# Kernel optimization log

Measured on AMD Instinct MI355X. Metric: run time of the kernel, lower is better.

## Reference

```python
"""Hybrid diffusion / flow-matching backbone: 4 layers over [context prefix | latent grid tokens].

Inputs:
  x      (BATCH, SEQ, D_MODEL)      noisy latent tokens, row = t // GRID_W, col = t % GRID_W
  c      (BATCH, D_MODEL)           per-sample conditioning (timestep + pooled condition)
  ctx    (BATCH, CTX_LEN, D_MODEL)  context tokens (un-noised prefix, no grid, no position)
  c_ctx  (D_MODEL,)                 learned constant modulation vector for context tokens
  plus all layer weights (see setup_inputs).
Output:
  (BATCH, SEQ, D_MODEL) latent residual stream after DEPTH layers.

Even layers: FNet-style 2-D Fourier mixing channel groups + grouped-query attention (QK-norm,
2-D axial rotary) as parallel head groups behind one combined input projection and one output
projection. Odd layers: bidirectional multi-scale retention in chunkwise-recurrent form.
Every layer is followed by a dense SwiGLU FFN. All sub-layers are adaLN-modulated.
"""
import jax
import jax.numpy as jnp
from jax import lax

D_MODEL = 2048
BATCH = 8
SEQ = 2048
DEPTH = 4

GRID_W = 64
CTX_LEN = 256
F32 = jnp.float32
EPS = 1e-6
ROPE_BASE = 10000.0
N_MOD = 6
N_EVEN = (DEPTH + 1) // 2
N_ODD = DEPTH // 2

FOURIER_GROUPS = 4
FOURIER_GROUP_DIM = D_MODEL // 16
FOURIER_DIM = FOURIER_GROUPS * FOURIER_GROUP_DIM
ATTN_HEAD_DIM = 128
ATTN_HEADS = (D_MODEL - FOURIER_DIM) // ATTN_HEAD_DIM
ATTN_KV_HEADS = 4
ATTN_GROUP = ATTN_HEADS // ATTN_KV_HEADS
ATTN_Q_BLOCK = 128
EVEN_IN_DIM = FOURIER_DIM + (ATTN_HEADS + 2 * ATTN_KV_HEADS) * ATTN_HEAD_DIM
EVEN_MIX_DIM = FOURIER_DIM + ATTN_HEADS * ATTN_HEAD_DIM

RET_HEADS = 8
RET_QK_DIM = D_MODEL // RET_HEADS
RET_V_DIM = 2 * RET_QK_DIM
RET_CHUNK = 128
ODD_IN_DIM = 2 * RET_HEADS * RET_QK_DIM + 2 * RET_HEADS * RET_V_DIM
ODD_MIX_DIM = RET_HEADS * RET_V_DIM

FFN_DIM = -(-8 * D_MODEL // 768) * 256


def rms_norm(x, eps=EPS):
    xf = x.astype(F32)
    return (xf * lax.rsqrt(jnp.mean(xf * xf, axis=-1, keepdims=True) + eps)).astype(x.dtype)


def modulate(x, shift, scale):
    return rms_norm(x) * (1.0 + scale) + shift


def grid_positions(n_tokens):
    rows = n_tokens // GRID_W
    row = jnp.repeat(jnp.arange(rows, dtype=jnp.int32), GRID_W)
    col = jnp.tile(jnp.arange(GRID_W, dtype=jnp.int32), rows)
    return row, col


def rope_1d(x, pos):
    dp = x.shape[-1]
    inv = ROPE_BASE ** (-jnp.arange(0, dp, 2, dtype=F32) / dp)
    ang = pos.astype(F32)[:, None] * inv[None, :]
    cos = jnp.cos(ang)[None, :, None, :]
    sin = jnp.sin(ang)[None, :, None, :]
    x1, x2 = jnp.split(x.astype(F32), 2, axis=-1)
    return jnp.concatenate([x1 * cos - x2 * sin, x2 * cos + x1 * sin], axis=-1).astype(x.dtype)


def axial_rope(x, row, col):
    half = x.shape[-1] // 2
    return jnp.concatenate([rope_1d(x[..., :half], row), rope_1d(x[..., half:], col)], axis=-1)


def head_rms_norm(x, gain):
    return rms_norm(x) * gain


def fourier_mix(u):
    b, t, _ = u.shape
    uf = u.astype(F32).reshape(b, t, FOURIER_GROUPS, FOURIER_GROUP_DIM)
    y = jnp.fft.fftn(uf, axes=(1, 3), norm='ortho').real
    return y.reshape(b, t, FOURIER_DIM).astype(u.dtype)


def softmax_attend(q, k, v):
    s = jnp.einsum('bqkgd,bskd->bkgqs', q.astype(F32), k.astype(F32)) * (ATTN_HEAD_DIM ** -0.5)
    p = jax.nn.softmax(s, axis=-1)
    return jnp.einsum('bkgqs,bskd->bqkgd', p, v.astype(F32)).astype(q.dtype)


def blocked_attend(q, k, v):
    b, t = q.shape[:2]
    nb = t // ATTN_Q_BLOCK
    qb = jnp.moveaxis(q.reshape(b, nb, ATTN_Q_BLOCK, *q.shape[2:]), 1, 0)
    ob = lax.map(lambda blk: softmax_attend(blk, k, v), qb)
    return jnp.moveaxis(ob, 0, 1).reshape(q.shape)


def split_even(p):
    b, t, _ = p.shape
    hq = ATTN_HEADS * ATTN_HEAD_DIM
    hkv = ATTN_KV_HEADS * ATTN_HEAD_DIM
    f, q, k, v = jnp.split(p, [FOURIER_DIM, FOURIER_DIM + hq, FOURIER_DIM + hq + hkv], axis=-1)
    return (f, q.reshape(b, t, ATTN_HEADS, ATTN_HEAD_DIM),
            k.reshape(b, t, ATTN_KV_HEADS, ATTN_HEAD_DIM),
            v.reshape(b, t, ATTN_KV_HEADS, ATTN_HEAD_DIM))


def group_heads(q):
    b, t = q.shape[:2]
    return q.reshape(b, t, ATTN_KV_HEADS, ATTN_GROUP, ATTN_HEAD_DIM)


def fourier_gqa_mixer(u_ctx, u_lat, w_in, w_out, q_gain, k_gain, need_ctx):
    b, n_lat, _ = u_lat.shape
    row, col = grid_positions(n_lat)
    f_c, q_c, k_c, v_c = split_even(u_ctx @ w_in)
    f_l, q_l, k_l, v_l = split_even(u_lat @ w_in)
    k_c = head_rms_norm(k_c, k_gain)
    k_l = axial_rope(head_rms_norm(k_l, k_gain), row, col)
    q_l = axial_rope(head_rms_norm(q_l, q_gain), row, col)
    k_all = jnp.concatenate([k_l, k_c], axis=1)
    v_all = jnp.concatenate([v_l, v_c], axis=1)
    a_l = blocked_attend(group_heads(q_l), k_all, v_all).reshape(b, n_lat, -1)
    o_l = jnp.concatenate([fourier_mix(f_l), a_l], axis=-1) @ w_out
    o_c = None
    if need_ctx:
        q_c = head_rms_norm(q_c, q_gain)
        a_c = softmax_attend(group_heads(q_c), k_c, v_c).reshape(b, u_ctx.shape[1], -1)
        o_c = jnp.concatenate([fourier_mix(f_c), a_c], axis=-1) @ w_out
    return o_c, o_l


def retention_scan(q, k, v, log_gamma, init_state, strict):
    b, h, t, _ = q.shape
    dv = v.shape[-1]
    n = t // RET_CHUNK
    idx = jnp.arange(RET_CHUNK, dtype=F32)
    diff = idx[:, None] - idx[None, :]
    lg = log_gamma.astype(F32)[:, None, None]
    mask = diff > 0 if strict else diff >= 0
    inner_decay = jnp.where(mask, jnp.exp(jnp.maximum(diff, 0.0) * lg), 0.0)
    q_decay = jnp.exp((idx + 1.0) * lg[:, :, 0])[..., None]
    k_decay = jnp.exp((RET_CHUNK - 1.0 - idx) * lg[:, :, 0])[..., None]
    chunk_decay = jnp.exp(RET_CHUNK * lg)

    def to_chunks(a):
        return jnp.moveaxis(a.reshape(b, h, n, RET_CHUNK, a.shape[-1]), 2, 0)

    def step(state, inp):
        qc, kc, vc = inp
        scores = jnp.einsum('bhid,bhjd->bhij', qc, kc) * inner_decay
        out = (jnp.einsum('bhij,bhje->bhie', scores, vc)
               + jnp.einsum('bhid,bhde->bhie', qc * q_decay, state))
        state = state * chunk_decay + jnp.einsum('bhjd,bhje->bhde', kc * k_decay, vc)
        return state, out

    final, out = lax.scan(step, init_state, (to_chunks(q), to_chunks(k), to_chunks(v)))
    return jnp.moveaxis(out, 0, 2).reshape(b, h, t, dv), final


def bidir_retention(q, k, v, lg_fwd, lg_bwd, init_fwd, init_bwd):
    o_f, s_f = retention_scan(q, k, v, lg_fwd, init_fwd, False)
    flip = lambda a: jnp.flip(a, axis=2)
    o_b, s_b = retention_scan(flip(q), flip(k), flip(v), lg_bwd, init_bwd, True)
    return o_f + flip(o_b), s_f, s_b


def split_odd(p):
    b, t, _ = p.shape
    dqk = RET_HEADS * RET_QK_DIM
    dvv = RET_HEADS * RET_V_DIM
    q, k, v, g = jnp.split(p, [dqk, 2 * dqk, 2 * dqk + dvv], axis=-1)
    return (q.reshape(b, t, RET_HEADS, RET_QK_DIM), k.reshape(b, t, RET_HEADS, RET_QK_DIM),
            v.reshape(b, t, RET_HEADS, RET_V_DIM), g)


def retention_mixer(u_ctx, u_lat, w_in, w_out, lg_fwd, lg_bwd, need_ctx):
    b, n_lat, _ = u_lat.shape
    row, col = grid_positions(n_lat)
    q_c, k_c, v_c, g_c = split_odd(u_ctx @ w_in)
    q_l, k_l, v_l, g_l = split_odd(u_lat @ w_in)
    q_l = axial_rope(q_l, row, col)
    k_l = axial_rope(k_l, row, col)
    bhtd = lambda a: jnp.swapaxes(a, 1, 2).astype(F32)
    k_scale = RET_QK_DIM ** -0.5
    zero = jnp.zeros((b, RET_HEADS, RET_QK_DIM, RET_V_DIM), F32)
    o_c, s_f, s_b = bidir_retention(bhtd(q_c), bhtd(k_c) * k_scale, bhtd(v_c), lg_fwd, lg_bwd, zero, zero)
    o_l, _, _ = bidir_retention(bhtd(q_l), bhtd(k_l) * k_scale, bhtd(v_l), lg_fwd, lg_bwd, s_f, s_b)

    def finish(o, g):
        t = o.shape[2]
        o = rms_norm(jnp.swapaxes(o, 1, 2)).reshape(b, t, ODD_MIX_DIM).astype(g.dtype)
        return (jax.nn.silu(g) * o) @ w_out

    out_l = finish(o_l, g_l)
    out_c = finish(o_c, g_c) if need_ctx else None
    return out_c, out_l


def swiglu(u, w_in, w_out):
    gate, up = jnp.split(u @ w_in, 2, axis=-1)
    return (jax.nn.silu(gate) * up) @ w_out


def setup_inputs(seed: int = 0) -> dict:
    key = jax.random.key(seed)
    ks = jax.random.split(key, 17)

    def dense(k, shape, fan_in):
        return jax.random.normal(k, shape, F32) * (fan_in ** -0.5)

    ret_base = jnp.log1p(-jnp.exp2(-5.0 - jnp.arange(RET_HEADS, dtype=F32)))
    return {
        'x': jax.random.normal(ks[0], (BATCH, SEQ, D_MODEL), F32),
        'c': jax.random.normal(ks[1], (BATCH, D_MODEL), F32),
        'ctx': jax.random.normal(ks[2], (BATCH, CTX_LEN, D_MODEL), F32),
        'c_ctx': jax.random.normal(ks[3], (D_MODEL,), F32),
        'w_mod': dense(ks[4], (DEPTH, D_MODEL, N_MOD * D_MODEL), D_MODEL),
        'b_mod': 0.01 * jax.random.normal(ks[5], (DEPTH, N_MOD * D_MODEL), F32),
        'w_in_even': dense(ks[6], (N_EVEN, D_MODEL, EVEN_IN_DIM), D_MODEL),
        'w_out_even': dense(ks[7], (N_EVEN, EVEN_MIX_DIM, D_MODEL), EVEN_MIX_DIM),
        'q_gain_even': 1.0 + 0.02 * jax.random.normal(ks[8], (N_EVEN, ATTN_HEAD_DIM), F32),
        'k_gain_even': 1.0 + 0.02 * jax.random.normal(ks[9], (N_EVEN, ATTN_HEAD_DIM), F32),
        'w_in_odd': dense(ks[10], (N_ODD, D_MODEL, ODD_IN_DIM), D_MODEL),
        'w_out_odd': dense(ks[11], (N_ODD, ODD_MIX_DIM, D_MODEL), ODD_MIX_DIM),
        'log_decay_fwd': ret_base[None] * (1.0 + 0.05 * jax.random.normal(ks[12], (N_ODD, RET_HEADS), F32)),
        'log_decay_bwd': ret_base[None] * (1.0 + 0.05 * jax.random.normal(ks[13], (N_ODD, RET_HEADS), F32)),
        'w_ffn_in': dense(ks[14], (DEPTH, D_MODEL, 2 * FFN_DIM), D_MODEL),
        'w_ffn_out': dense(ks[15], (DEPTH, FFN_DIM, D_MODEL), FFN_DIM),
    }


def reference(x, c, ctx, c_ctx, w_mod, b_mod, w_in_even, w_out_even, q_gain_even, k_gain_even,
              w_in_odd, w_out_odd, log_decay_fwd, log_decay_bwd, w_ffn_in, w_ffn_out):
    h_lat, h_ctx = x, ctx
    cond_lat = jax.nn.silu(c)
    cond_ctx = jax.nn.silu(c_ctx)[None]
    for i in range(DEPTH):
        need_ctx = i < DEPTH - 1
        mod_l = (cond_lat @ w_mod[i] + b_mod[i])[:, None, :]
        mod_c = (cond_ctx @ w_mod[i] + b_mod[i])[:, None, :]
        sh1, sc1, g1, sh2, sc2, g2 = jnp.split(mod_l, N_MOD, axis=-1)
        csh1, csc1, cg1, csh2, csc2, cg2 = jnp.split(mod_c, N_MOD, axis=-1)
        u_l = modulate(h_lat, sh1, sc1)
        u_c = modulate(h_ctx, csh1, csc1)
        j = i // 2
        if i % 2 == 0:
            o_c, o_l = fourier_gqa_mixer(u_c, u_l, w_in_even[j], w_out_even[j],
                                         q_gain_even[j], k_gain_even[j], need_ctx)
        else:
            o_c, o_l = retention_mixer(u_c, u_l, w_in_odd[j], w_out_odd[j],
                                       log_decay_fwd[j], log_decay_bwd[j], need_ctx)
        h_lat = h_lat + g1 * o_l
        h_lat = h_lat + g2 * swiglu(modulate(h_lat, sh2, sc2), w_ffn_in[i], w_ffn_out[i])
        if need_ctx:
            h_ctx = h_ctx + cg1 * o_c
            h_ctx = h_ctx + cg2 * swiglu(modulate(h_ctx, csh2, csc2), w_ffn_in[i], w_ffn_out[i])
    return h_lat
```

## Files before the change

### kernel.hip

```cpp
#include <hip/hip_runtime.h>
#include <cstdio>
#include <cstdint>
#include <cmath>
#ifndef WGM_SET
#define WGM_SET 8
#endif
namespace pg8 {
#define PG8_LAS __attribute__((address_space(3)))
typedef unsigned short bf16_t;
typedef short bf16x8 __attribute__((ext_vector_type(8)));
typedef float f32x4 __attribute__((ext_vector_type(4)));
typedef unsigned u32x4 __attribute__((ext_vector_type(4)));
constexpr int BM = 256, BK = 64, HALF = 128, HTB = HALF * BK * 2  , STAGE_BYTES = 8 * HTB, NXCD = 8, WGM = WGM_SET;

__host__ __device__ __forceinline__ int lds_byte(int r, int c) { const int st = (r >> 4) * 2 + (c >> 5), rr = r & 15, cc = c & 31, ob = rr * 64 + cc * 2; return st * 1024 + (ob ^ (((ob >> 9) & 1) << 5)); }
__host__ __device__ __forceinline__ void stage_rc(int b, int& R, int& C) { const int st = b / 1024, sb = b % 1024, swz = sb ^ (((sb >> 9) & 1) << 5); R = (st >> 1) * 16 + swz / 64; C = (st & 1) * 32 + (swz % 64) / 2; }
__host__ __device__ __forceinline__ int perm32(int rho) { const int n = rho >> 4, i = rho & 15; return 8 * (i >> 2) + 4 * n + (i & 3); }

struct Unit { int pm, pn, kt0, nkt, split; };
struct Gemm { const bf16_t* A; const bf16_t* Bt; int M, N, K; };

#ifndef WGM_WIDE
#define WGM_WIDE WGM
#endif
// ... 491 lines not shown
static_assert(WS_MIX + (size_t)MROWS * DM * 2 <= WS_END && WS_OB + (size_t)MROWS * OMIX * 2 <= WS_END && WS_P + (size_t)MROWS * OIN * 2 <= WS_R, "d_ws map");
constexpr int CW_TMO = 0, CW_CODE = 1, CW_BAR = 4096;
constexpr int RING_OFF = 0, RING_BYTES = 131072;
constexpr int LDSCTL_OFF = 158720, MISC_OFF = LDSCTL_OFF + 320;
constexpr int LDS_BYTES = 159744;
static_assert(MISC_OFF + 128 <= LDS_BYTES, "LDS map");

#define GAS __attribute__((address_space(1)))
#define LAS __attribute__((address_space(3)))
typedef unsigned short bf16;
typedef unsigned v4u __attribute__((ext_vector_type(4)));
typedef unsigned v2u __attribute__((ext_vector_type(2)));
typedef float f32x4 __attribute__((ext_vector_type(4)));
typedef short bf16x8 __attribute__((ext_vector_type(8)));
typedef short s16x4 __attribute__((ext_vector_type(4)));
typedef GAS unsigned gu32;
#define RLX_AGENT __ATOMIC_RELAXED, __HIP_MEMORY_SCOPE_AGENT
#define LDS_WAIT() asm volatile("s_waitcnt lgkmcnt(0)" ::: "memory")
#define VM_WAIT() asm volatile("s_waitcnt vmcnt(0)" ::: "memory")
typedef __bf16 bf16x2_t __attribute__((ext_vector_type(2)));
typedef float f32x2_t __attribute__((ext_vector_type(2)));
__device__ __forceinline__ unsigned pk2(float lo, float hi) { const f32x2_t v = {lo, hi}; const bf16x2_t b = __builtin_convertvector(v, bf16x2_t); return __builtin_bit_cast(unsigned, b); }
__device__ __forceinline__ float bflo(unsigned w) { return __uint_as_float(w << 16); }
__device__ __forceinline__ float bfhi(unsigned w) { return __uint_as_float(w & 0xffff0000u); }
__device__ __forceinline__ float silu(float g) { return g / (1.0f + __expf(-g)); }

#define XB_TMO      128
#define XB_XCNT(j)  (256  + 64 * (j))
#define XB_XSUB(j)  (1280 + 64 * (j))
#define XB_XGEN(j)  (2304 + 64 * (j))
#define XB_TOP      3328
#define XB_TOPGEN   3392
#define XCD_BAR_WORDS 3456
#define XB_SPIN_CAP (1u << 18)

__device__ __forceinline__ unsigned xb_ld(unsigned* p)              { return __hip_atomic_load(p, __ATOMIC_RELAXED, __HIP_MEMORY_SCOPE_AGENT); }
__device__ __forceinline__ unsigned xb_add(unsigned* p, unsigned v) { return __hip_atomic_fetch_add(p, v, __ATOMIC_RELAXED, __HIP_MEMORY_SCOPE_AGENT); }
__device__ __forceinline__ unsigned xb_xcc_id() { return (unsigned)__builtin_amdgcn_s_getreg((3 << 11) | 20) & 0xFu; }
#define XB_SPIN(cond, bar) do { unsigned _sp = 0; while (cond) { __builtin_amdgcn_s_sleep(1); \
    if ((++_sp & 255u) == 0u) { if (xb_ld(&(bar)[XB_TMO])) break; if (_sp > XB_SPIN_CAP) { atomicAdd(&(bar)[XB_TMO], 1u); break; } } } } while (0)

struct XcdBarrier {
    unsigned* bar; unsigned x;
    volatile LAS unsigned* st;
};

__device__ __forceinline__ XcdBarrier xcd_barrier_post(unsigned* bar, volatile LAS unsigned* st) {
    XcdBarrier b; b.bar = bar; b.x = xb_xcc_id(); b.st = st;
    if (threadIdx.x == 0) (void)xb_add(&bar[XB_XCNT(b.x)], 1u);
    return b;
}
__device__ __forceinline__ void xcd_barrier_complete(unsigned* bar, unsigned x, unsigned& nloc, unsigned& nx) {
    const unsigned G = gridDim.x * gridDim.y * gridDim.z;
    unsigned sum, cnt, mine, sp = 0u;
    for (;;) {
        sum = 0u; cnt = 0u; mine = 0u;
#pragma unroll
        for (unsigned j = 0; j < 16; ++j) { const unsigned c = xb_ld(&bar[XB_XCNT(j)]); sum += c; cnt += (c > 0u) ? 1u : 0u; mine = (j == x) ? c : mine; }
        if (sum == G) break;
        __builtin_amdgcn_s_sleep(1);
        if ((++sp & 255u) == 0u) { if (xb_ld(&bar[XB_TMO])) break; if (sp > XB_SPIN_CAP) { atomicAdd(&bar[XB_TMO], 1u); break; } }
    }
    nloc = mine > 0u ? mine : 1u; nx = cnt > 0u ? cnt : 1u;
}

__device__ __forceinline__ void xcd_barrier(const XcdBarrier& b) {
    asm volatile("s_waitcnt vmcnt(0)" ::: "memory");
    __syncthreads();
    if (threadIdx.x == 0) {
        unsigned* bar = b.bar;
        __builtin_amdgcn_s_waitcnt(0);
        unsigned nloc = b.st[0], nx = b.st[1];
        if (nloc == 0u) { xcd_barrier_complete(bar, b.x, nloc, nx); b.st[0] = nloc; b.st[1] = nx; }
        const unsigned old = xb_add(&bar[XB_XSUB(b.x)], 1u);
        const unsigned gen = old / nloc;
        if (old + 1u == (gen + 1u) * nloc) {
            __builtin_amdgcn_fence(__ATOMIC_RELEASE, "agent");
            asm volatile("s_waitcnt vmcnt(0)" ::: "memory");
            const unsigned og = xb_add(&bar[XB_TOP], 1u);
            const unsigned tg = og / nx;
            if (og + 1u == (tg + 1u) * nx) xb_add(&bar[XB_TOPGEN], 1u);
            else XB_SPIN(xb_ld(&bar[XB_TOPGEN]) == tg, bar);
            __builtin_amdgcn_fence(__ATOMIC_ACQUIRE, "agent");
            xb_add(&bar[XB_XGEN(b.x)], 1u);
            asm volatile("s_waitcnt vmcnt(0)" ::: "memory");
        } else {
            XB_SPIN(xb_ld(&bar[XB_XGEN(b.x)]) == gen, bar);
            __builtin_amdgcn_fence(__ATOMIC_ACQUIRE, "agent");
            asm volatile("s_waitcnt vmcnt(0)" ::: "memory");
        }
    }
    __syncthreads();
}

struct Args { const float* in[16]; float* out; unsigned char* ws; int ph_lo, ph_hi; };
static_assert(sizeof(Args) == 18 * 8 + 8, "Args has no padding");

struct Frame {
    LAS unsigned char* lds;
    volatile LAS unsigned* MISC;
    gu32* ctl;
    GAS unsigned char* ws;
    GAS float* out;
    int wave, vcu, G;
};
__device__ __forceinline__ int tid_opaque() { int t = threadIdx.x; asm volatile("" : "+v"(t)); return t; }
#define IN_X(F) ((const float*)(const GAS float*)A.in[0])
#define IN_C(F) ((const float*)(const GAS float*)A.in[1])
#define IN_CTX(F) ((const float*)(const GAS float*)A.in[2])
#define IN_CCTX(F) ((const float*)(const GAS float*)A.in[3])
#define IN_WMOD(F) ((const float*)(const GAS float*)A.in[4])
#define IN_BMOD(F) ((const float*)(const GAS float*)A.in[5])
#define IN_WINE(F) ((const float*)(const GAS float*)A.in[6])
#define IN_WOUTE(F) ((const float*)(const GAS float*)A.in[7])
#define IN_QG(F) ((const float*)(const GAS float*)A.in[8])
#define IN_KG(F) ((const float*)(const GAS float*)A.in[9])
#define IN_WINO(F) ((const float*)(const GAS float*)A.in[10])
#define IN_WOUTO(F) ((const float*)(const GAS float*)A.in[11])
#define IN_LDF(F) ((const float*)(const GAS float*)A.in[12])
#define IN_LDB(F) ((const float*)(const GAS float*)A.in[13])
#define IN_WFIN(F) ((const float*)(const GAS float*)A.in[14])
#define IN_WFOUT(F) ((const float*)(const GAS float*)A.in[15])
#define WSF(F, off) ((float*)((F).ws + (off)))
#define WSB(F, off) ((bf16*)((F).ws + (off)))
__device__ __forceinline__ float shx(float v, int k, int lane) { return __int_as_float(__builtin_amdgcn_ds_bpermute((lane ^ k) << 2, __float_as_int(v))); }
__device__ __forceinline__ float wave_sum(float v, int lane) {
#pragma unroll
    for (int o = 1; o < 64; o <<= 1) v += shx(v, o, lane);
    return v;
}
__device__ __forceinline__ void p0_transpose_item(const float* W, int K, int N, bf16* WT, int k0, int n0, int drow0, float scale, LAS float* scr, int lane) {
    const int kr = lane >> 4, c4 = (lane & 15) * 4;
    f32x4 v[16];
#pragma unroll
    for (int i = 0; i < 16; ++i) v[i] = *(const GAS f32x4*)(W + (size_t)(k0 + 4 * i + kr) * N + n0 + c4);
#pragma unroll
    for (int i = 0; i < 16; ++i) { LAS float* d = scr + (4 * i + kr) * 65 + c4; d[0] = v[i][0]; d[1] = v[i][1]; d[2] = v[i][2]; d[3] = v[i][3]; }
    LDS_WAIT(); asm volatile("" ::: "memory");
    const int c = lane & 7;
#pragma unroll
    for (int j = 0; j < 8; ++j) { const int n = (lane >> 3) + 8 * j; const LAS float* s = scr + (8 * c) * 65 + n;
        v4u o; o.x = pk2(s[0 * 65] * scale, s[1 * 65] * scale); o.y = pk2(s[2 * 65] * scale, s[3 * 65] * scale); o.z = pk2(s[4 * 65] * scale, s[5 * 65] * scale); o.w = pk2(s[6 * 65] * scale, s[7 * 65] * scale);
        *(GAS v4u*)(WT + (size_t)(drow0 + n) * K + k0 + 8 * c) = o; }
    LDS_WAIT(); asm volatile("" ::: "memory");
}
__device__ __forceinline__ void p0_conv(const float* W, bf16* WT, int K, int N, int kind, int r, LAS float* scr, int lane) {
    const int nbn = N / 64, per = (K / 64) * nbn, inst = r / per, rr = r - inst * per, kb = rr / nbn, nb = rr - kb * nbn, n0 = nb * 64;
    int drow0 = n0; float scale = 1.0f;
    if (kind == 2) { if (n0 >= 2048 && n0 < 4096) scale = 0.0625f;
        if (n0 < 4096) { const int d = n0 & 255, half = d >> 7, bj = (d >> 6) & 1; drow0 = (n0 & ~255) + 128 * bj + 64 * half; } }
    if (kind == 4) { const int bj = n0 >= FFN ? 1 : 0, hc = n0 - bj * FFN; drow0 = 256 * (hc >> 7) + 128 * bj + (hc & 127); }
    p0_transpose_item(W + (size_t)inst * K * N, K, N, WT + (size_t)inst * K * N, kb * 64, n0, drow0, scale, scr, lane);
}
#ifndef BUILD_SPLITTAB
#define BUILD_SPLITTAB 0
#endif
#ifndef PRO_GW
#define PRO_GW 3
#endif
__device__ __forceinline__ void ph_prologue(Frame& F, const Args& A) {
    const int tid = tid_opaque(), lane = tid & 63;
    constexpr int COND_BYTES = NSET * DM * 4;
    LAS float* cond = (LAS float*)(F.lds + RING_OFF);
    for (int i = tid; i < NSET * DM; i += NWAVES * 64) { const int s = i >> 11, k = i & 2047; const float v = (s < 8) ? IN_C(F)[s * DM + k] : IN_CCTX(F)[k]; cond[i] = v / (1.0f + expf(-v)); }
    LDS_WAIT(); __syncthreads();
    if (F.wave < PRO_GW) {
        for (int item = F.wave * F.G + F.vcu; item < 4 * 192; item += PRO_GW * F.G) {
            const int layer = item / 192, kk = lane >> 4, col = (item - layer * 192) * 64 + (lane & 15) * 4;
            const float* wp = IN_WMOD(F) + (size_t)layer * DM * MODW + (size_t)kk * MODW + col;
            f32x4 acc[NSET];
#pragma unroll
            for (int s = 0; s < NSET; ++s) acc[s] = (f32x4){0.f, 0.f, 0.f, 0.f};
            for (int k = 0; k < DM; k += 32) {
                f32x4 w[8];
#pragma unroll
                for (int u = 0; u < 8; ++u) w[u] = *(const GAS f32x4*)(wp + (size_t)(k + 4 * u) * MODW);
#pragma unroll
                for (int u = 0; u < 8; ++u)
#pragma unroll
                    for (int s = 0; s < NSET; ++s) acc[s] += w[u] * cond[s * DM + k + 4 * u + kk];
            }
#pragma unroll
            for (int s = 0; s < NSET; ++s)
#pragma unroll
                for (int x = 0; x < 4; ++x) { float t = acc[s][x]; t += shx(t, 16, lane); t += shx(t, 32, lane); acc[s][x] = t; }
            if (kk == 0) { const f32x4 bm = *(const GAS f32x4*)(IN_BMOD(F) + layer * MODW + col);
#pragma unroll
                for (int s = 0; s < NSET; ++s) *(GAS f32x4*)(WSF(F, WS_MOD) + (size_t)(layer * NSET + s) * MODW + col) = acc[s] + bm; }
        }
    } else {
        LAS float* scr = (LAS float*)(F.lds + RING_OFF + COND_BYTES + (F.wave - PRO_GW) * 16640);
        const int tw = (F.wave - PRO_GW) * F.G + F.vcu, NTW = (NWAVES - PRO_GW) * F.G;
        constexpr int I0 = 2 * 32 * 48, I1 = 2 * 32 * 32, I2 = 2 * 32 * 192, I3 = 2 * 64 * 32, I4 = 4 * 32 * 176, I5 = 4 * 88 * 32;
        for (int it = tw; it < I0 + I1 + I2 + I3 + I4 + I5; it += NTW) {
            int r = it;
            if (r < I0) { p0_conv(IN_WINE(F), WSB(F, WS_W_INE), DM, EIN, 0, r, scr, lane); continue; } r -= I0;
            if (r < I1) { p0_conv(IN_WOUTE(F), WSB(F, WS_W_OUTE), DM, DM, 1, r, scr, lane); continue; } r -= I1;
            if (r < I2) { p0_conv(IN_WINO(F), WSB(F, WS_W_INO), DM, OIN, 2, r, scr, lane); continue; } r -= I2;
            if (r < I3) { p0_conv(IN_WOUTO(F), WSB(F, WS_W_OUTO), OMIX, DM, 3, r, scr, lane); continue; } r -= I3;
            if (r < I4) { p0_conv(IN_WFIN(F), WSB(F, WS_W_FIN), DM, FFN2, 4, r, scr, lane); continue; } r -= I4;
            p0_conv(IN_WFOUT(F), WSB(F, WS_W_FOUT), FFN, DM, 5, r, scr, lane);
        }
    }
    const int gw = F.vcu * NWAVES + F.wave, NGW = F.G * NWAVES;
    if (BUILD_SPLITTAB && gw == 0) {
        pg8::StaticOrder so; so.init(MROWS, DM, F.G, 0); const int nfull = (so.nwg / F.G) * F.G; int* tab = (int*)(F.ws + WS_SPLITTAB);
        for (int e = lane; e < 576; e += 64) { int val = 0;
            for (int idx = nfull; idx < so.nwg; ++idx) { pg8::Unit u; so.map(idx, u); if (u.pm * 8 + u.pn == e) val = idx - nfull + 1; }
            tab[e] = val; }
    }
    const int gt = gw * 64 + lane, NGT = NGW * 64;
    for (int i = gt; i < 4096 * 256; i += NGT) {
        const int m = i >> 8, k0 = (i & 255) * 8, part = m >> 11, to = m & 2047; unsigned w[4];
#pragma unroll
        for (int u = 0; u < 4; ++u) { float s0, c0, s1, c1; sincospif((float)((to * (k0 + 2 * u)) & 2047) * (1.0f / 1024.0f), &s0, &c0); sincospif((float)((to * (k0 + 2 * u + 1)) & 2047) * (1.0f / 1024.0f), &s1, &c1);
            w[u] = pk2((part ? s0 : c0) * 0.022097086912079608f, (part ? s1 : c1) * 0.022097086912079608f); }
        *(GAS v4u*)(WSB(F, WS_WTL) + (size_t)m * 2048 + k0) = (v4u){w[0], w[1], w[2], w[3]};
    }
    for (int i = gt; i < 512 * 32; i += NGT) {
        const int m = i >> 5, k0 = (i & 31) * 8, part = m >> 8, to = m & 255; unsigned w[4];
#pragma unroll
        for (int u = 0; u < 4; ++u) { float s0, c0, s1, c1; sincospif((float)((to * (k0 + 2 * u)) & 255) * (1.0f / 128.0f), &s0, &c0); sincospif((float)((to * (k0 + 2 * u + 1)) & 255) * (1.0f / 128.0f), &s1, &c1);
            w[u] = pk2((part ? s0 : c0) * 0.0625f, (part ? s1 : c1) * 0.0625f); }
        *(GAS v4u*)(WSB(F, WS_WTC) + (size_t)m * 256 + k0) = (v4u){w[0], w[1], w[2], w[3]};
    }
    for (int i = gt; i < 512 * 128; i += NGT) {
        const int n = i >> 7, k0 = (i & 127) * 8, g = n >> 7, kq = n & 127, part = k0 >> 9, g2 = (k0 >> 7) & 3; unsigned w[4];
#pragma unroll
        for (int u = 0; u < 4; ++u) { float s0, c0, s1, c1; const int cc = (k0 & 127) + 2 * u; sincospif((float)((cc * kq) & 127) * (1.0f / 64.0f), &s0, &c0); sincospif((float)(((cc + 1) * kq) & 127) * (1.0f / 64.0f), &s1, &c1);
            const float a0 = (part ? -s0 : c0) * 0.08838834764831845f, a1 = (part ? -s1 : c1) * 0.08838834764831845f;
            w[u] = (g == g2) ? pk2(a0, a1) : 0u; }
        *(GAS v4u*)(WSB(F, WS_CB) + (size_t)n * 1024 + k0) = (v4u){w[0], w[1], w[2], w[3]};
    }
    for (int i = gt; i < 64 * 32; i += NGT) { const int pos = i >> 5, f = i & 31; const double inv = exp2(-(double)(2 * f) / 64.0 * 13.287712379549449), a = (double)pos * inv;
        WSF(F, WS_ROPE_E)[2 * i] = (float)cos(a); WSF(F, WS_ROPE_E)[2 * i + 1] = (float)sin(a); }
    for (int i = gt; i < 64 * 64; i += NGT) { const int pos = i >> 6, f = i & 63; const double inv = exp2(-(double)(2 * f) / 128.0 * 13.287712379549449), a = (double)pos * inv;
        WSF(F, WS_ROPE_O)[2 * i] = (float)cos(a); WSF(F, WS_ROPE_O)[2 * i + 1] = (float)sin(a); }
}
__device__ __forceinline__ void ph_modulate(Frame& F, const Args& A, int layer, int which, int skipctx, int merge, int from_x) {
    const int lane = tid_opaque() & 63;
    const int gw = F.vcu * NWAVES + F.wave, NGW = F.G * NWAVES, R = (MROWS + NGW - 1) / NGW;
    const int m0 = gw * R, m1 = (m0 + R < MROWS) ? m0 + R : MROWS;
    f32x4 sh[8], sc[8], v[8], vn[8]; int curset = -1;
#define MOD_SRC(m_, b_, t_) (from_x ? (const GAS f32x4*)((t_) >= SEQ ? IN_CTX(F) + (size_t)((b_) * CTXL + (t_) - SEQ) * DM : IN_X(F) + (size_t)((b_) * SEQ + (t_)) * DM) + lane : (const GAS f32x4*)(WSF(F, WS_H) + (size_t)(m_) * DM) + lane)
    if (m0 < MROWS) { const int b = m0 / TPB, t = m0 - b * TPB; const GAS f32x4* sr = MOD_SRC(m0, b, t);
#pragma unroll
        for (int j = 0; j < 8; ++j) vn[j] = sr[64 * j]; }
#pragma unroll 1
    for (int m = m0; m < m1; ++m) {
        const int b = m / TPB, t = m - b * TPB, isctx = t >= SEQ, set = isctx ? 8 : b;
#pragma unroll
        for (int j = 0; j < 8; ++j) v[j] = vn[j];
        if (m + 1 < m1) { const int b2 = (m + 1) / TPB, t2 = (m + 1) - b2 * TPB; const GAS f32x4* sr = MOD_SRC(m + 1, b2, t2);
#pragma unroll
            for (int j = 0; j < 8; ++j) vn[j] = sr[64 * j]; }
        if (skipctx && isctx) continue;
        if (set != curset) { curset = set; const float* shp = WSF(F, WS_MOD) + (size_t)(layer * NSET + set) * MODW + which * 3 * DM;
#pragma unroll
            for (int j = 0; j < 8; ++j) { sh[j] = *((const GAS f32x4*)shp + lane + 64 * j); sc[j] = *((const GAS f32x4*)(shp + DM) + lane + 64 * j) + 1.0f; } }
        if (merge) {
            GAS f32x4* hr = (GAS f32x4*)(WSF(F, WS_H) + (size_t)m * DM) + lane;
            const int pm = m >> 8; const int* tab = (const int*)(F.ws + WS_SPLITTAB) + pm * 8;
#pragma unroll
            for (int j = 0; j < 8; ++j) { const int sl = __builtin_amdgcn_readfirstlane(tab[j]);
                if (sl) { const GAS f32x4* dp = (const GAS f32x4*)(WSF(F, WS_DELTA) + (size_t)(sl - 1) * 4 * 65536 + (size_t)(m & 255) * 256) + lane;
                    const f32x4 d0 = dp[0], d1 = dp[16384], d2 = dp[32768], d3 = dp[49152];
                    v[j] = v[j] + ((d0 + d1) + (d2 + d3)); hr[64 * j] = v[j]; } }
        }
        float ss = 0.f;
#pragma unroll
        for (int j = 0; j < 8; ++j) { ss += (v[j][0] * v[j][0] + v[j][1] * v[j][1]) + (v[j][2] * v[j][2] + v[j][3] * v[j][3]); }
        const float rstd = 1.0f / sqrtf(wave_sum(ss, lane) * (1.0f / DM) + EPS);
        GAS v2u* o8 = (GAS v2u*)(WSB(F, WS_XN) + (size_t)m * DM) + lane;
#pragma unroll
        for (int j = 0; j < 8; ++j) { const f32x4 y = v[j] * rstd * sc[j] + sh[j]; o8[64 * j] = (v2u){pk2(y[0], y[1]), pk2(y[2], y[3])}; }
    }
#undef MOD_SRC
}
__device__ __forceinline__ void ph_qk_even(Frame& F, const Args& A, int j2) {
    const int gw = F.vcu * NWAVES + F.wave, NGW = F.G * NWAVES, l = tid_opaque() & 63;
    const float* qg = IN_QG(F) + j2 * 128 + (l & 15) * 8; const float* kg = IN_KG(F) + j2 * 128 + (l & 15) * 8;
    float gq[8], gk[8];
#pragma unroll
    for (int x = 0; x < 8; ++x) { gq[x] = qg[x]; gk[x] = kg[x]; }
    for (int m = gw; m < MROWS; m += NGW) {
        const int b = m / TPB, t = m - b * TPB, lat = t < SEQ;
        const int half = (l >> 3) & 1, pos = half ? (t & 63) : (t >> 6), isx2 = (l >> 2) & 1;
        f32x4 tb[4];
        if (lat) {
#pragma unroll
            for (int q = 0; q < 4; ++q) tb[q] = *(const GAS f32x4*)(WSF(F, WS_ROPE_E) + (size_t)(pos * 32 + (l & 3) * 8 + 2 * q) * 2);
        }
        GAS v4u* pr = (GAS v4u*)(WSB(F, WS_P) + (size_t)m * EIN + 512) + l;
#pragma unroll
        for (int j = 3; j < 4; ++j) {
            const v4u raw = pr[64 * j];
            float v[8] = {bflo(raw.x), bfhi(raw.x), bflo(raw.y), bfhi(raw.y), bflo(raw.z), bfhi(raw.z), bflo(raw.w), bfhi(raw.w)};
            float ss = 0.f;
#pragma unroll
            for (int x = 0; x < 8; ++x) ss += v[x] * v[x];
            ss += shx(ss, 1, l); ss += shx(ss, 2, l); ss += shx(ss, 4, l); ss += shx(ss, 8, l);
            const float rstd = 1.0f / sqrtf(ss * (1.0f / 128.0f) + EPS);
            const bool isq = (4 * j + (l >> 4)) < 12;
#pragma unroll
            for (int x = 0; x < 8; ++x) v[x] = v[x] * rstd * (isq ? gq[x] : gk[x]);
            if (lat) {
#pragma unroll
                for (int x = 0; x < 8; ++x) { const float p = shx(v[x], 4, l); const float cs = tb[x >> 1][(x & 1) * 2], sn = tb[x >> 1][(x & 1) * 2 + 1];
                    v[x] = isx2 ? (v[x] * cs + p * sn) : (v[x] * cs - p * sn); }
            }
            pr[64 * j] = (v4u){pk2(v[0], v[1]), pk2(v[2], v[3]), pk2(v[4], v[5]), pk2(v[6], v[7])};
        }
    }
    LAS bf16* scr = (LAS bf16*)(F.lds + RING_OFF + F.wave * 9216);
    for (int it = gw; it < NBATCH * 288; it += NGW) {
        const int b = it / 288, r = it - b * 288; int t0, c0, isc;
        if (r < 256) { isc = 0; t0 = (r >> 3) * 64; c0 = (r & 7) * 64; } else { isc = 1; t0 = ((r - 256) >> 3) * 64; c0 = ((r - 256) & 7) * 64; }
        const bf16* src = WSB(F, WS_P) + (size_t)(b * TPB + (isc ? SEQ : 0) + t0) * EIN + c0;
#pragma unroll
        for (int i = 0; i < 8; ++i) { const int rr = i * 8 + (l >> 3), ch = l & 7; const v4u val = *(const GAS v4u*)(src + (size_t)rr * EIN + ch * 8); *(LAS v4u*)(scr + rr * 72 + ch * 8) = val; }
        LDS_WAIT(); asm volatile("" ::: "memory");
        bf16* dst = isc ? WSB(F, WS_FTC) + (size_t)(b * 512 + c0) * CTXL + t0 : WSB(F, WS_FT) + (size_t)(b * 512 + c0) * SEQ + t0;
        const int ld = isc ? CTXL : SEQ;
#pragma unroll
        for (int i = 0; i < 8; ++i) { const int cc = i * 8 + (l >> 3), tc = (l & 7) * 8; const LAS bf16* s = scr + tc * 72 + cc;
            v4u o; o.x = (unsigned)s[0] | ((unsigned)s[72] << 16); o.y = (unsigned)s[144] | ((unsigned)s[216] << 16); o.z = (unsigned)s[288] | ((unsigned)s[360] << 16); o.w = (unsigned)s[432] | ((unsigned)s[504] << 16);
            *(GAS v4u*)(dst + (size_t)cc * ld + tc) = o; }
        LDS_WAIT(); asm volatile("" ::: "memory");
    }
}
__device__ __forceinline__ void ph_rope_odd(Frame& F) {
    const int gw = F.vcu * NWAVES + F.wave, NGW = F.G * NWAVES, l = tid_opaque() & 63;
    for (int m = gw; m < MROWS; m += NGW) {
        const int b = m / TPB, t = m - b * TPB;
        if (t >= SEQ) continue;
        const int half = (l >> 4) & 1, pos = half ? (t & 63) : (t >> 6), isx2 = (l >> 3) & 1;
        f32x4 tb[4];
#pragma unroll
        for (int q = 0; q < 4; ++q) tb[q] = *(const GAS f32x4*)(WSF(F, WS_ROPE_O) + (size_t)(pos * 64 + (l & 7) * 8 + 2 * q) * 2);
        GAS v4u* pr = (GAS v4u*)(WSB(F, WS_P) + (size_t)m * OIN) + l;
#pragma unroll
        for (int j = 0; j < 8; ++j) {
            const v4u raw = pr[64 * j];
            float v[8] = {bflo(raw.x), bfhi(raw.x), bflo(raw.y), bfhi(raw.y), bflo(raw.z), bfhi(raw.z), bflo(raw.w), bfhi(raw.w)};
#pragma unroll
            for (int x = 0; x < 8; ++x) { const float p = shx(v[x], 8, l); const float cs = tb[x >> 1][(x & 1) * 2], sn = tb[x >> 1][(x & 1) * 2 + 1];
                v[x] = isx2 ? (v[x] * cs + p * sn) : (v[x] * cs - p * sn); }
            pr[64 * j] = (v4u){pk2(v[0], v[1]), pk2(v[2], v[3]), pk2(v[4], v[5]), pk2(v[6], v[7])};
        }
    }
}
__device__ __forceinline__ void ph_comb(Frame& F, int skipctx, int dry = 0) {
    const int gw = F.vcu * NWAVES + F.wave, NGW = F.G * NWAVES, l = tid_opaque() & 63;
    for (int m = gw; m < MROWS; m += NGW) {
        const int b = m / TPB, t = m - b * TPB;
// ... 242 lines not shown
                    for (int et = 0; et < 8; ++et) O[et] = __builtin_amdgcn_mfma_f32_16x16x32_bf16(q0, sf[et], O[et], 0, 0, 0);
                    RET_SB();
                    if (s + 2 < 8) { q0 = RD_Q(s + 2);
#pragma unroll
                        for (int jt = 0; jt < 4; ++jt) k0[jt] = RD_K(jt, s + 2); }
#pragma unroll
                    for (int et = 0; et < 8; ++et) sf[et] = RD_ST(et, s + 1);
                    RET_SB();
#pragma unroll
                    for (int jt = 0; jt < 4; ++jt) sT[jt] = __builtin_amdgcn_mfma_f32_16x16x32_bf16(k1[jt], q1, sT[jt], 0, 0, 0);
                    RET_SB();
#pragma unroll
                    for (int et = 0; et < 8; ++et) O[et] = __builtin_amdgcn_mfma_f32_16x16x32_bf16(q1, sf[et], O[et], 0, 0, 0);
                    RET_SB();
                }
            }
#pragma unroll
            for (int et = 0; et < 8; ++et) O[et] = O[et] * cd;
            bf16x8 pA[2];
#pragma unroll
            for (int s2 = 0; s2 < 2; ++s2) { float v[8];
#pragma unroll
                for (int jj = 0; jj < 8; ++jj) { const int jt = 2 * s2 + (jj >> 2), r = jj & 3, diff = (16 * wa + cl) - (16 * jt + 4 * gl + r);
                    const bool keep = dir == 0 ? diff >= 0 : diff > 0;
                    v[jj] = keep ? sT[jt][r] : 0.f; }
                pA[s2] = pack8(v); }
            RET_SB();
            {
#define RD_VA(et, s2) cat8(ldstr(lds + V_OFF + (32 * (s2) + 4 * g + q4) * V_LD + (16 * (et) + 4 * p4) * 2), ldstr(lds + V_OFF + (32 * (s2) + 4 * g + q4 + 16) * V_LD + (16 * (et) + 4 * p4) * 2))
                bf16x8 va[2][2], vb[2][2];
#pragma unroll
                for (int q = 0; q < 2; ++q) { va[q][0] = RD_VA(q, 0); va[q][1] = RD_VA(q, 1); }
#pragma unroll
                for (int et = 0; et < 8; et += 4) {
#pragma unroll
                    for (int q = 0; q < 2; ++q) { vb[q][0] = RD_VA(et + 2 + q, 0); vb[q][1] = RD_VA(et + 2 + q, 1); }
                    RET_SB();
#pragma unroll
                    for (int q = 0; q < 2; ++q) { O[et + q] = __builtin_amdgcn_mfma_f32_16x16x32_bf16(pA[0], va[q][0], O[et + q], 0, 0, 0); O[et + q] = __builtin_amdgcn_mfma_f32_16x16x32_bf16(pA[1], va[q][1], O[et + q], 0, 0, 0); }
                    RET_SB();
                    if (et + 4 < 8) {
#pragma unroll
                        for (int q = 0; q < 2; ++q) { va[q][0] = RD_VA(et + 4 + q, 0); va[q][1] = RD_VA(et + 4 + q, 1); } }
                    RET_SB();
#pragma unroll
                    for (int q = 0; q < 2; ++q) { O[et + 2 + q] = __builtin_amdgcn_mfma_f32_16x16x32_bf16(pA[0], vb[q][0], O[et + 2 + q], 0, 0, 0); O[et + 2 + q] = __builtin_amdgcn_mfma_f32_16x16x32_bf16(pA[1], vb[q][1], O[et + 2 + q], 0, 0, 0); }
                    RET_SB();
                }
#undef RD_VA
            }
            {
                bf16* ob = Oo + (size_t)(dir == 0 ? rowbase : rowbase - 63) * OMIX;
#pragma unroll
                for (int r = 0; r < 4; ++r) { const int i = 16 * wa + 4 * g + r; const float rf = __builtin_amdgcn_exp2f((float)(16 * wa + 4 * gl + r - 63) * lg2v);
                    const unsigned off = (unsigned)(dir == 0 ? i : 63 - i) * OMIX;
#pragma unroll
                    for (int et = 0; et < 8; ++et) ob[off + 16 * et] = (bf16)(pk2(O[et][r] * rf, 0.f) & 0xffffu); }
            }
#undef RD_Q
#undef RD_K
#undef RD_ST
            }
            RET_BAR();
        }
    } else {
        const int wb = w - 4;
        v4u vreg[4];
        RET_LOADB(0);
        f32x4 st[2][2][8];
#pragma unroll
        for (int a = 0; a < 2; ++a)
#pragma unroll
            for (int d = 0; d < 2; ++d)
#pragma unroll
                for (int e = 0; e < 8; ++e) st[a][d][e] = (f32x4){0.f, 0.f, 0.f, 0.f};
        for (int n = 0; n < 36; ++n) {
            RET_STAGEB();
            RET_BAR();
            if (n + 1 < 36) RET_LOADB(n + 1);
            bf16x8 ka[2][2][2];
#pragma unroll
            for (int s2 = 0; s2 < 2; ++s2)
#pragma unroll
                for (int dp = 0; dp < 2; ++dp)
#pragma unroll
                    for (int dt = 0; dt < 2; ++dt) { const LAS unsigned char* kp = lds + K_OFF + (32 * s2 + 4 * g + q4) * K_LD + (64 * wb + 32 * dp + 8 * p4 + 4 * dt) * 2; ka[s2][dp][dt] = cat8(ldstr(kp), ldstr(kp + 16 * K_LD)); }
#define RD_V4(it) cat8(ldstr(lds + V_OFF + (32 * ((it) >> 3) + 4 * g + q4) * V_LD + (16 * ((it) & 7) + 4 * p4) * 2), ldstr(lds + V_OFF + (32 * ((it) >> 3) + 4 * g + q4 + 16) * V_LD + (16 * ((it) & 7) + 4 * p4) * 2))
            bf16x8 vbc = RD_V4(0), vbn = vbc;
            RET_SB();
#pragma unroll
            for (int a = 0; a < 2; ++a)
#pragma unroll
                for (int d = 0; d < 2; ++d)
#pragma unroll
                    for (int e = 0; e < 8; ++e) st[a][d][e] *= cd;
            RET_SB();
#pragma unroll
            for (int it = 0; it < 16; ++it) {
                if (it < 15) vbn = RD_V4(it + 1);
                RET_SB();
#pragma unroll
                for (int dp = 0; dp < 2; ++dp)
#pragma unroll
                    for (int dt = 0; dt < 2; ++dt) st[dp][dt][it & 7] = __builtin_amdgcn_mfma_f32_16x16x32_bf16(ka[it >> 3][dp][dt], vbc, st[dp][dt][it & 7], 0, 0, 0);
                RET_SB();
                vbc = vbn;
            }
#undef RD_V4
            RET_BAR();
            if (n + 1 < 36) {
#pragma unroll
                for (int dp = 0; dp < 2; ++dp)
#pragma unroll
                    for (int et = 0; et < 8; ++et)
                        *(LAS v4u*)(lds + ST_OFF + (16 * et + c) * ST_LD + (64 * wb + 32 * dp + 8 * g) * 2) = (v4u){pk2(st[dp][0][et][0], st[dp][0][et][1]), pk2(st[dp][0][et][2], st[dp][0][et][3]), pk2(st[dp][1][et][0], st[dp][1][et][1]), pk2(st[dp][1][et][2], st[dp][1][et][3])};
            }
        }
    }
#undef RET_LOADA
#undef RET_STAGEA
#undef RET_LOADB
#undef RET_STAGEB
#undef RET_ROWBASE
}
}
__device__ __forceinline__ void ph_retention(Frame& F, const Args& A, int j2, int noctx) {
    for (int item = F.vcu; item < 512; item += F.G) {
        const int es = item & 3, dir = (item >> 2) & 1, h = (item >> 3) & 7, b = item >> 6;
        const float lg = (dir ? IN_LDB(F) : IN_LDF(F))[j2 * 8 + h];
#ifndef RET_SPEC
#define RET_SPEC 1
#endif
#if RET_SPEC
        ret::ret_item_spec(F.lds + RING_OFF, WSB(F, WS_P), dir ? WSB(F, WS_OB) : WSB(F, WS_OF), b, h, dir, es, lg, noctx);
#else
        ret::ret_item(F.lds + RING_OFF, WSB(F, WS_P), dir ? WSB(F, WS_OB) : WSB(F, WS_OF), b, h, dir, es, lg);
#endif
    }
}
__global__ void __launch_bounds__(NWAVES * 64, 2) dit_fwd(Args args) {
    extern __shared__ __attribute__((aligned(16))) unsigned char lds[];
    Frame F0;
    F0.lds = (LAS unsigned char*)lds;
    F0.MISC = (volatile LAS unsigned*)(F0.lds + MISC_OFF);
    F0.wave = __builtin_amdgcn_readfirstlane((int)threadIdx.x >> 6);
    F0.G = gridDim.x; { const int bx = blockIdx.x; F0.vcu = (F0.G % 8 == 0) ? (bx % 8) * (F0.G / 8) + bx / 8 : bx; }
    F0.ws = (GAS unsigned char*)args.ws; F0.out = (GAS float*)args.out;
    F0.ctl = (gu32*)(F0.ws + WS_CTL);
    for (int u = threadIdx.x; u < (LDS_BYTES - LDSCTL_OFF) / 4; u += NWAVES * 64) ((LAS unsigned*)(F0.lds + LDSCTL_OFF))[u] = 0u;
    __syncthreads();
    XcdBarrier bar; bar.bar = (unsigned*)(F0.ctl + CW_BAR); bar.x = 0; bar.st = nullptr;
    if (MK_N_LAUNCHES == 1) bar = xcd_barrier_post((unsigned*)(F0.ctl + CW_BAR), F0.MISC + 8);
    const int lo = args.ph_lo, hi = args.ph_hi;
#ifndef RESID_G
#define RESID_G 0
#endif
#ifndef GEMM_SP2
#define GEMM_SP2 true
#endif
#ifndef GEMM_ALIGN
#define GEMM_ALIGN true
#endif
#ifndef PROBE_BAR2
#define PROBE_BAR2 0
#endif
#ifndef SPLITK
#define SPLITK 0
#endif
#ifndef SITE_MASK
#define SITE_MASK 0xffffffffu
#endif
#define SITE(n) (((SITE_MASK) >> (n)) & 1u)
#define IN(k) (lo <= (k) && (k) < hi)
#define SEAM(k) do { if ((k) + 1 < hi) { if (MK_N_LAUNCHES == 1) { XcdBarrier bv_ = bar; asm volatile("" : "+s"(bv_.bar)); xcd_barrier(bv_); if (PROBE_BAR2) { XcdBarrier bw_ = bar; asm volatile("" : "+s"(bw_.bar)); xcd_barrier(bw_); } } } } while (0)
#define LAUNDER(Fv) Frame Fv = F0; asm volatile("" : "+s"(Fv.ws), "+s"(Fv.out), "+s"(Fv.G), "+s"(Fv.vcu), "+s"(Fv.wave), "+s"(cid))
#define GEMM_CALL1(EPI, g_, S_, E_) pg8::gemm_phase<EPI, pg8::TokOrder, GEMM_ALIGN, GEMM_SP2>(F.lds + RING_OFF, g_, S_, E_)
#ifdef PROBE_GEMM_STORE2
#define GEMM_CALL(EPI, g_, S_, E_) do { for (int rep_ = 0; rep_ < 2; ++rep_) { GEMM_CALL1(EPI, g_, S_, E_); __syncthreads(); } } while (0)
#else
#define GEMM_CALL(EPI, g_, S_, E_) GEMM_CALL1(EPI, g_, S_, E_)
#endif
#ifdef PROBE_GEMM_RESID2
#define GEMM_CALLR(g_, S_, E_) do { pg8::EpiResid E2_ = E_; for (int rep_ = 0; rep_ < 2; ++rep_) { E2_.dry = rep_; GEMM_CALL1(pg8::EpiResid, g_, S_, E2_); __syncthreads(); } } while (0)
#else
#define GEMM_CALLR(g_, S_, E_) GEMM_CALL1(pg8::EpiResid, g_, S_, E_)
#endif
    int cid = (int)blockIdx.x;

    if (SITE(0) && IN(0)) { LAUNDER(F); ph_prologue(F, args);
#ifdef PROBE_PRO2
        __syncthreads(); { LAUNDER(F2); ph_prologue(F2, args); }
#endif
        SEAM(0); }
    for (int L = 0; L < 4; ++L) {
        const int pb = 1 + 9 * L, j2 = L >> 1, even = !(L & 1), last = (L == 3);
        if (SITE(1) && IN(pb + 0)) { LAUNDER(F); ph_modulate(F, args, L, 0, 0, SPLITK && L >= 1, L == 0);
#ifdef PROBE_MOD2
            { LAUNDER(F2); ph_modulate(F2, args, L, 0, 0, 0, L == 0); }
#endif
            SEAM(pb + 0); }
        if (SITE(2) && IN(pb + 1)) { LAUNDER(F);
            const int N = even ? EIN : OIN;
            pg8::Gemm g{WSB(F, WS_XN), even ? WSB(F, WS_W_INE) + (size_t)j2 * EIN * DM : WSB(F, WS_W_INO) + (size_t)j2 * OIN * DM, MROWS, N, DM};
            pg8::TokOrder S; if (last) S.init2(MLAT, N, DM, F.G, cid, 1, 0, 1); else S.init2(MROWS, N, DM, F.G, cid, 0, 0);
            pg8::EpiStore E{WSB(F, WS_P), N, even ? 0 : 3, WSF(F, WS_ROPE_O)};
            GEMM_CALL(pg8::EpiStore, g, S, E);
            SEAM(pb + 1);
        }
        if (even) {
            if (SITE(3) && IN(pb + 2)) { LAUNDER(F); ph_qk_even(F, args, j2); SEAM(pb + 2); }
            if (IN(pb + 3)) {
                if (SITE(4)) { LAUNDER(F); pg8::Gemm g{WSB(F, WS_WTL), WSB(F, WS_FT), 4096, 4096, 2048}; pg8::TokOrder S; S.init2(4096, 4096, 2048, F.G, cid, 0, 0); pg8::EpiStore E{WSB(F, WS_Z), 1024, 1, nullptr}; GEMM_CALL(pg8::EpiStore, g, S, E); }
                if (SITE(14)) { LAUNDER(F); pg8::Gemm g{WSB(F, WS_WTC), WSB(F, WS_FTC), 512, 4096, 256}; pg8::TokOrder S; S.init2(512, 4096, 256, F.G, cid, 0, 0); pg8::EpiStore E{WSB(F, WS_Z), 1024, 2, nullptr}; GEMM_CALL(pg8::EpiStore, g, S, E); }
                if (SITE(5)) { LAUNDER(F); ph_attention(F, args, j2); }
#ifdef PROBE_ATT2
                { LAUNDER(F); ph_attention(F, args, j2); }
#endif
                SEAM(pb + 3);
            }
            if (SITE(6) && IN(pb + 4)) { LAUNDER(F);
                pg8::Gemm g{WSB(F, WS_Z), WSB(F, WS_CB), MROWS, 512, 1024}; pg8::TokOrder S; S.init2(MROWS, 512, 1024, F.G, cid, 0, 0); pg8::EpiStore E{WSB(F, WS_MIX), DM, 0, nullptr};
                GEMM_CALL(pg8::EpiStore, g, S, E);
                SEAM(pb + 4);
            }
        } else {
            if (SITE(8) && IN(pb + 3)) { LAUNDER(F); ph_retention(F, args, j2, last);
#ifdef PROBE_RET2
                { LAUNDER(F2); ph_retention(F2, args, j2, last); }
#endif
                SEAM(pb + 3); }
            if (SITE(9) && IN(pb + 4)) { LAUNDER(F); ph_comb(F, last);
#ifdef PROBE_COMB2
                { LAUNDER(F2); ph_comb(F2, last, 1); }
#endif
                SEAM(pb + 4); }
        }
        if (SITE(10) && IN(pb + 5)) { LAUNDER(F); const float* gates = WSF(F, WS_MOD) + (size_t)L * NSET * MODW;
            const int K = even ? DM : OMIX, Ml = last ? MLAT : MROWS;
            pg8::Gemm g{even ? WSB(F, WS_MIX) : WSB(F, WS_OF), even ? WSB(F, WS_W_OUTE) + (size_t)j2 * DM * DM : WSB(F, WS_W_OUTO) + (size_t)j2 * DM * OMIX, Ml, DM, K};
            pg8::TokOrder S; S.init2(Ml, DM, K, F.G, cid, last, SPLITK && L > 0, 0, last ? 0 : RESID_G);
            pg8::EpiResid E{WSF(F, WS_H), gates, 2 * DM, nullptr, WSF(F, WS_DELTA), 0, L == 0 ? (const float*)(const GAS float*)args.in[0] : nullptr, (const float*)(const GAS float*)args.in[2]};
            GEMM_CALLR(g, S, E);
            SEAM(pb + 5);
        }
        if (SITE(11) && IN(pb + 6)) { LAUNDER(F); ph_modulate(F, args, L, 1, last, SPLITK && !last && L > 0, 0);
#ifdef PROBE_MOD2
            { LAUNDER(F2); ph_modulate(F2, args, L, 1, last, 0, 0); }
#endif
            SEAM(pb + 6); }
        if (SITE(12) && IN(pb + 7)) { LAUNDER(F);
            const int Ml = last ? MLAT : MROWS;
            pg8::Gemm g{WSB(F, WS_XN), WSB(F, WS_W_FIN) + (size_t)L * FFN2 * DM, Ml, FFN2, DM};
            pg8::TokOrder S; S.init2(Ml, FFN2, DM, F.G, cid, last, 0);
            pg8::EpiSwiglu E{WSB(F, WS_P), FFN};
            GEMM_CALL(pg8::EpiSwiglu, g, S, E);
            SEAM(pb + 7);
        }
        if (SITE(13) && IN(pb + 8)) { LAUNDER(F); const float* gates = WSF(F, WS_MOD) + (size_t)L * NSET * MODW;
            const int Ml = last ? MLAT : MROWS;
            pg8::Gemm g{WSB(F, WS_P), WSB(F, WS_W_FOUT) + (size_t)L * DM * FFN, Ml, DM, FFN};
            pg8::TokOrder S; S.init2(Ml, DM, FFN, F.G, cid, last, SPLITK, 0, last ? 0 : RESID_G);
            pg8::EpiResid E{WSF(F, WS_H), gates, 5 * DM, last ? (float*)F.out : nullptr, WSF(F, WS_DELTA), 0, nullptr, nullptr};
            GEMM_CALLR(g, S, E);
            SEAM(pb + 8);
        }
    }
#undef IN
#undef SEAM
#undef LAUNDER
#undef GEMM_CALL
}

extern "C" void kernel_launch(void* const* d_in, const int* in_sizes, int n_in, void* d_out, int out_size, void* d_ws, size_t ws_size, hipStream_t stream) {
    static int grid = 0;
    if (grid == 0) {
        if (n_in != 16 || out_size != MLAT * DM || ws_size < WS_END) { fprintf(stderr, "kernel_launch: unexpected shapes: n_in %d out %d ws %zu (need %zu)\n", n_in, out_size, ws_size, (size_t)WS_END); grid = -1; return; }
        int dev = 0, cus = 0, per_cu = 0;
        if (hipGetDevice(&dev) != hipSuccess || hipDeviceGetAttribute(&cus, hipDeviceAttributeMultiprocessorCount, dev) != hipSuccess) { fprintf(stderr, "kernel_launch: device query failed\n"); grid = -1; return; }
        if (hipFuncSetAttribute((const void*)dit_fwd, hipFuncAttributeMaxDynamicSharedMemorySize, LDS_BYTES) != hipSuccess) { fprintf(stderr, "kernel_launch: hipFuncSetAttribute failed\n"); grid = -1; return; }
        if (hipOccupancyMaxActiveBlocksPerMultiprocessor(&per_cu, (const void*)dit_fwd, NWAVES * 64, LDS_BYTES) != hipSuccess || per_cu < 1)
            fprintf(stderr, "kernel_launch: note: occupancy query reports %d workgroups per CU\n", per_cu);
        (void)hipGetLastError();
        grid = cus;
    }
    if (grid < 0) return;
    if (hipMemsetAsync((char*)d_ws + WS_CTL, 0, CTL_ZERO_BYTES, stream) != hipSuccess) { fprintf(stderr, "kernel_launch: memset failed\n"); return; }
    Args a{};
    for (int i = 0; i < 16; ++i) a.in[i] = (const float*)d_in[i];
    a.out = (float*)d_out; a.ws = (unsigned char*)d_ws;
#if MK_N_LAUNCHES == 1
    a.ph_lo = 0; a.ph_hi = N_PHASES;
    hipLaunchKernelGGL(dit_fwd, dim3(grid), dim3(NWAVES * 64), LDS_BYTES, stream, a);
#else
    for (int p = 0; p < N_PHASES; ++p) { a.ph_lo = p; a.ph_hi = p + 1; hipLaunchKernelGGL(dit_fwd, dim3(grid), dim3(NWAVES * 64), LDS_BYTES, stream, a); }
#endif
    const hipError_t le = hipPeekAtLastError();
    if (le != hipSuccess) fprintf(stderr, "kernel_launch: launch failed: %s\n", hipGetErrorName(le));
}
```

Baseline: 9.517 ms.

## Defer per-layer weight transposition into idle CUs during GEMM tail waves

The prologue now converts and transposes only layer 0's weights. The weights for each later layer are converted by workgroups left idle in the tail wave of the previous layer's out-projection and FFN GEMMs (cid >= S.rem), split by tunable fractions. This moves weight-conversion work off the serial prologue and into otherwise-idle compute slots. The risk is that the conversion delays the phase seam or competes for bandwidth, and correctness depends on each layer's weights being finished before the barrier.

```diff
diff --git a/kernel.hip b/kernel.hip
--- a/kernel.hip
+++ b/kernel.hip
@@ -667,6 +667,30 @@
     if (kind == 4) { const int bj = n0 >= FFN ? 1 : 0, hc = n0 - bj * FFN; drow0 = 256 * (hc >> 7) + 128 * bj + (hc & 127); }
     p0_transpose_item(W + (size_t)inst * K * N, K, N, WT + (size_t)inst * K * N, kb * 64, n0, drow0, scale, scr, lane);
 }
+__device__ __forceinline__ int conv_layer_count(int L) { return (L & 1) ? (32 * 192 + 64 * 32 + 32 * 176 + 88 * 32) : (32 * 48 + 32 * 32 + 32 * 176 + 88 * 32); }
+__device__ __forceinline__ void conv_layer_item(Frame& F, const Args& A, int L, int r, LAS float* scr, int lane) {
+    const int j2 = L >> 1;
+    if (L & 1) {
+        constexpr int P0 = 32 * 192, P1 = 64 * 32;
+        if (r < P0) { p0_conv(IN_WINO(F), WSB(F, WS_W_INO), DM, OIN, 2, r + j2 * P0, scr, lane); return; } r -= P0;
+        if (r < P1) { p0_conv(IN_WOUTO(F), WSB(F, WS_W_OUTO), OMIX, DM, 3, r + j2 * P1, scr, lane); return; } r -= P1;
+    } else {
+        constexpr int P0 = 32 * 48, P1 = 32 * 32;
+        if (r < P0) { p0_conv(IN_WINE(F), WSB(F, WS_W_INE), DM, EIN, 0, r + j2 * P0, scr, lane); return; } r -= P0;
+        if (r < P1) { p0_conv(IN_WOUTE(F), WSB(F, WS_W_OUTE), DM, DM, 1, r + j2 * P1, scr, lane); return; } r -= P1;
+    }
+    constexpr int P4 = 32 * 176, P5 = 88 * 32;
+    if (r < P4) { p0_conv(IN_WFIN(F), WSB(F, WS_W_FIN), DM, FFN2, 4, r + L * P4, scr, lane); return; } r -= P4;
+    p0_conv(IN_WFOUT(F), WSB(F, WS_W_FOUT), FFN, DM, 5, r + L * P5, scr, lane);
+}
+__device__ __forceinline__ void conv_in_tail(Frame& F, const Args& A, int L, int lo, int hi, int widx, int nw) {
+    const int lane = tid_opaque() & 63;
+    LAS float* scr = (LAS float*)(F.lds + RING_OFF + F.wave * 16640);
+    for (int r = lo + widx * NWAVES + F.wave; r < hi; r += nw * NWAVES) conv_layer_item(F, A, L, r, scr, lane);
+}
+#ifndef LATE_CONV
+#define LATE_CONV 1
+#endif
 #ifndef BUILD_SPLITTAB
 #define BUILD_SPLITTAB 0
 #endif
@@ -706,6 +730,9 @@
     } else {
         LAS float* scr = (LAS float*)(F.lds + RING_OFF + COND_BYTES + (F.wave - PRO_GW) * 16640);
         const int tw = (F.wave - PRO_GW) * F.G + F.vcu, NTW = (NWAVES - PRO_GW) * F.G;
+#if LATE_CONV
+        for (int it = tw; it < conv_layer_count(0); it += NTW) conv_layer_item(F, A, 0, it, scr, lane);
+#else
         constexpr int I0 = 2 * 32 * 48, I1 = 2 * 32 * 32, I2 = 2 * 32 * 192, I3 = 2 * 64 * 32, I4 = 4 * 32 * 176, I5 = 4 * 88 * 32;
         for (int it = tw; it < I0 + I1 + I2 + I3 + I4 + I5; it += NTW) {
             int r = it;
@@ -716,6 +743,7 @@
             if (r < I4) { p0_conv(IN_WFIN(F), WSB(F, WS_W_FIN), DM, FFN2, 4, r, scr, lane); continue; } r -= I4;
             p0_conv(IN_WFOUT(F), WSB(F, WS_W_FOUT), FFN, DM, 5, r, scr, lane);
         }
+#endif
     }
     const int gw = F.vcu * NWAVES + F.wave, NGW = F.G * NWAVES;
     if (BUILD_SPLITTAB && gw == 0) {
@@ -1264,6 +1292,15 @@
     XcdBarrier bar; bar.bar = (unsigned*)(F0.ctl + CW_BAR); bar.x = 0; bar.st = nullptr;
     if (MK_N_LAUNCHES == 1) bar = xcd_barrier_post((unsigned*)(F0.ctl + CW_BAR), F0.MISC + 8);
     const int lo = args.ph_lo, hi = args.ph_hi;
+#ifndef LATE_F_FIN
+#define LATE_F_FIN 0
+#endif
+#ifndef LATE_F_EVEN
+#define LATE_F_EVEN 15
+#endif
+#ifndef LATE_F_ODD
+#define LATE_F_ODD 30
+#endif
 #ifndef RESID_G
 #define RESID_G 0
 #endif
@@ -1353,6 +1390,10 @@
             pg8::TokOrder S; S.init2(Ml, DM, K, F.G, cid, last, SPLITK && L > 0, 0, last ? 0 : RESID_G);
             pg8::EpiResid E{WSF(F, WS_H), gates, 2 * DM, nullptr, WSF(F, WS_DELTA), 0, L == 0 ? (const float*)(const GAS float*)args.in[0] : nullptr, (const float*)(const GAS float*)args.in[2]};
             GEMM_CALLR(g, S, E);
+#if LATE_CONV
+            if (!last && cid >= S.rem && S.rem > 0) { const int cnt = conv_layer_count(L + 1), c0 = (cnt * LATE_F_FIN) / 100, c1 = c0 + (cnt * (even ? LATE_F_EVEN : LATE_F_ODD)) / 100;
+                conv_in_tail(F, args, L + 1, c0, c1, cid - S.rem, F.G - S.rem); }
+#endif
             SEAM(pb + 5);
         }
         if (SITE(11) && IN(pb + 6)) { LAUNDER(F); ph_modulate(F, args, L, 1, last, SPLITK && !last && L > 0, 0);
@@ -1366,6 +1407,10 @@
             pg8::TokOrder S; S.init2(Ml, FFN2, DM, F.G, cid, last, 0);
             pg8::EpiSwiglu E{WSB(F, WS_P), FFN};
             GEMM_CALL(pg8::EpiSwiglu, g, S, E);
+#if LATE_CONV
+            if (!last && LATE_F_FIN > 0 && cid >= S.rem && S.rem > 0) { const int cnt = conv_layer_count(L + 1), c0 = (cnt * LATE_F_FIN) / 100;
+                conv_in_tail(F, args, L + 1, 0, c0, cid - S.rem, F.G - S.rem); }
+#endif
             SEAM(pb + 7);
         }
         if (SITE(13) && IN(pb + 8)) { LAUNDER(F); const float* gates = WSF(F, WS_MOD) + (size_t)L * NSET * MODW;
@@ -1374,6 +1419,10 @@
             pg8::TokOrder S; S.init2(Ml, DM, FFN, F.G, cid, last, SPLITK, 0, last ? 0 : RESID_G);
             pg8::EpiResid E{WSF(F, WS_H), gates, 5 * DM, last ? (float*)F.out : nullptr, WSF(F, WS_DELTA), 0, nullptr, nullptr};
             GEMM_CALLR(g, S, E);
+#if LATE_CONV
+            if (!last && cid >= S.rem && S.rem > 0) { const int cnt = conv_layer_count(L + 1), c1 = (cnt * LATE_F_FIN) / 100 + (cnt * (even ? LATE_F_EVEN : LATE_F_ODD)) / 100;
+                conv_in_tail(F, args, L + 1, c1, cnt, cid - S.rem, F.G - S.rem); }
+#endif
             SEAM(pb + 8);
         }
     }
```

Measured after the change: 9.446 ms. About the same (-0.7%).
